# Kernel tuning notes

Measured on AMD Instinct MI355X. Metric: run time of the kernel, lower is better.

The kernel has to match this reference:

```python
import jax
import jax.numpy as jnp
from jax import lax
import numpy as np

D_MODEL = 2048
BATCH = 4
SEQ = 2048
DEPTH = 1

HEAD_DIM = 128
NSA_HEADS = 8
NSA_KV_HEADS = 2
NSA_GROUP = NSA_HEADS // NSA_KV_HEADS
CMP_BLOCK = 32
CMP_STRIDE = 16
CMP_HIDDEN = 256
SEL_BLOCK = 64
SEL_TOP = 8
WINDOW = 512
MLA_HEADS = 8
MLA_Q_RANK = 384
MLA_KV_RANK = 256
MLA_NOPE_DIM = 128
MLA_ROPE_DIM = 64
MLA_V_DIM = 128
ROPE_THETA = 10000.0
D_FF = 5632
Q_BLOCK = 128
EPS = 1e-6
NEG = -1e30
FORCE_SCORE = 1e4

NSA_WIDTH = NSA_HEADS * HEAD_DIM
MLA_WIDTH = MLA_HEADS * MLA_V_DIM
MIX_WIDTH = NSA_WIDTH + MLA_WIDTH
NSA_KV_WIDTH = NSA_KV_HEADS * HEAD_DIM
MLA_QK_DIM = MLA_NOPE_DIM + MLA_ROPE_DIM
IN_SPLITS = (NSA_WIDTH,) + (NSA_KV_WIDTH,) * 6 + (NSA_HEADS * 3, MLA_Q_RANK, MLA_KV_RANK, MLA_ROPE_DIM)
IN_DIM = sum(IN_SPLITS)


def rms_norm(x, g):
    xf = x.astype(jnp.float32)
    y = xf * lax.rsqrt(jnp.mean(xf * xf, axis=-1, keepdims=True) + EPS)
    return (y * g.astype(jnp.float32)).astype(x.dtype)


def swiglu(x, w_gate, w_up, w_down):
    return (jax.nn.silu(x @ w_gate) * (x @ w_up)) @ w_down


def masked_softmax(scores, mask):
    s = jnp.where(mask, scores.astype(jnp.float32), NEG)
    p = jax.nn.softmax(s, axis=-1)
    return jnp.where(mask, p, 0.0)


def alibi_slopes(n):
    return 2.0 ** (-8.0 * jnp.arange(1, n + 1, dtype=jnp.float32) / n)


def rope(x, pos):
    half = x.shape[-1] // 2
    inv = ROPE_THETA ** (-jnp.arange(half, dtype=jnp.float32) / half)
    ang = pos.astype(jnp.float32)[:, None] * inv[None, :]
    cos = jnp.cos(ang)[None, :, None, :]
    sin = jnp.sin(ang)[None, :, None, :]
    x1 = x[..., :half].astype(jnp.float32)
    x2 = x[..., half:].astype(jnp.float32)
    return jnp.concatenate([x1 * cos - x2 * sin, x2 * cos + x1 * sin], axis=-1).astype(x.dtype)


def compress_blocks(kv, cmp_idx, pos_emb, w1, w2):
    B = kv.shape[0]
    n_cmp = cmp_idx.shape[0]
    blocks = kv[:, cmp_idx] + pos_emb[None, None, :, None, :]
    flat = blocks.transpose(0, 1, 3, 2, 4).reshape(B, n_cmp, NSA_KV_HEADS, CMP_BLOCK * HEAD_DIM)
    return jax.nn.gelu(flat @ w1) @ w2


def nsa_mixer(q, k_cmp, v_cmp, k_sel, v_sel, k_win, v_win, gates, q_gain, k_gains,
              cmp_pos_k, cmp_w1_k, cmp_w2_k, cmp_pos_v, cmp_w1_v, cmp_w2_v):
    B, S = q.shape[0], q.shape[1]
    H, G, R, D = NSA_HEADS, NSA_KV_HEADS, NSA_GROUP, HEAD_DIM
    slopes = alibi_slopes(H).reshape(G, R)
    scale = D ** -0.5
    q = rms_norm(q.reshape(B, S, H, D), q_gain).reshape(B, S, G, R, D)
    gates = gates.reshape(B, S, G, R, 3)

    n_cmp = (S - CMP_BLOCK) // CMP_STRIDE + 1
    cmp_idx = np.arange(n_cmp)[:, None] * CMP_STRIDE + np.arange(CMP_BLOCK)[None, :]
    kc = rms_norm(compress_blocks(k_cmp.reshape(B, S, G, D), cmp_idx, cmp_pos_k, cmp_w1_k, cmp_w2_k), k_gains[0])
    vc = compress_blocks(v_cmp.reshape(B, S, G, D), cmp_idx, cmp_pos_v, cmp_w1_v, cmp_w2_v)
    cmp_end = jnp.asarray(cmp_idx[:, -1], jnp.int32)
    cmp_centre = jnp.asarray(cmp_idx[:, 0] + 0.5 * (CMP_BLOCK - 1), jnp.float32)

    n_sel = S // SEL_BLOCK
    top = min(SEL_TOP, n_sel)
    sel_start_np = np.arange(n_sel) * SEL_BLOCK
    overlap = jnp.asarray((cmp_idx[:, :1] < sel_start_np[None, :] + SEL_BLOCK)
                          & (cmp_idx[:, -1:] >= sel_start_np[None, :]), jnp.float32)
    sel_start = jnp.asarray(sel_start_np, jnp.int32)
    ks = rms_norm(k_sel.reshape(B, S, G, D), k_gains[1])
    ks_blocks = ks.reshape(B, n_sel, SEL_BLOCK, G, D).transpose(0, 3, 1, 2, 4)
    vs_blocks = v_sel.reshape(B, n_sel, SEL_BLOCK, G, D).transpose(0, 3, 1, 2, 4)
    bi = jnp.arange(B)[:, None, None, None]
    gi = jnp.arange(G)[None, :, None, None]

    kw = rms_norm(k_win.reshape(B, S, G, D), k_gains[2])
    kw_pad = jnp.pad(kw, ((0, 0), (WINDOW, 0), (0, 0), (0, 0)))
    vw_pad = jnp.pad(v_win.reshape(B, S, G, D), ((0, 0), (WINDOW, 0), (0, 0), (0, 0)))
    n_win = WINDOW + Q_BLOCK

    def block(qb):
        q0 = qb * Q_BLOCK
        t = q0 + jnp.arange(Q_BLOCK)
        qq = lax.dynamic_slice_in_dim(q, q0, Q_BLOCK, axis=1)
        gb = lax.dynamic_slice_in_dim(gates, q0, Q_BLOCK, axis=1)

        dist_c = t[:, None].astype(jnp.float32) - cmp_centre[None, :]
        s_c = jnp.einsum('bqgrd,bngd->bgrqn', qq, kc) * scale - slopes[:, :, None, None] * dist_c
        p_c = masked_softmax(s_c, cmp_end[None, :] <= t[:, None])
        o_c = jnp.einsum('bgrqn,bngd->bqgrd', p_c.astype(vc.dtype), vc)

        imp = jnp.einsum('bgrqn,ns->bgqs', p_c, overlap)
        blk = jnp.arange(n_sel)
        forced = (blk[None, :] == 0) | (blk[None, :] == t[:, None] // SEL_BLOCK)
        future = sel_start[None, :] > t[:, None]
        imp = jnp.where(future, NEG, jnp.where(forced, FORCE_SCORE, imp))
        _, idx = lax.top_k(imp, top)
        kg = ks_blocks[bi, gi, idx].reshape(B, G, Q_BLOCK, top * SEL_BLOCK, D)
        vg = vs_blocks[bi, gi, idx].reshape(B, G, Q_BLOCK, top * SEL_BLOCK, D)
        s_pos = (idx[..., None] * SEL_BLOCK + jnp.arange(SEL_BLOCK)).reshape(B, G, Q_BLOCK, top * SEL_BLOCK)
        dist_s = t[None, None, :, None] - s_pos
        s_s = (jnp.einsum('bqgrd,bgqkd->bgrqk', qq, kg) * scale
               - slopes[None, :, :, None, None] * dist_s[:, :, None].astype(jnp.float32))
        p_s = masked_softmax(s_s, (dist_s >= 0)[:, :, None])
        o_s = jnp.einsum('bgrqk,bgqkd->bqgrd', p_s.astype(vg.dtype), vg)

        kwb = lax.dynamic_slice_in_dim(kw_pad, q0, n_win, axis=1)
        vwb = lax.dynamic_slice_in_dim(vw_pad, q0, n_win, axis=1)
        w_pos = q0 - WINDOW + jnp.arange(n_win)
        dist_w = t[:, None] - w_pos[None, :]
        m_w = (w_pos[None, :] >= 0) & (dist_w >= 0) & (dist_w < WINDOW)
        s_w = (jnp.einsum('bqgrd,bkgd->bgrqk', qq, kwb) * scale
               - slopes[:, :, None, None] * dist_w.astype(jnp.float32))
        p_w = masked_softmax(s_w, m_w)
        o_w = jnp.einsum('bgrqk,bkgd->bqgrd', p_w.astype(vwb.dtype), vwb)

        return gb[..., 0:1] * o_c + gb[..., 1:2] * o_s + gb[..., 2:3] * o_w

    out = lax.map(block, jnp.arange(S // Q_BLOCK))
    return out.transpose(1, 0, 2, 3, 4, 5).reshape(B, S, NSA_WIDTH)


def mla_mixer(c_q, c_kv, k_rope, q_a_gain, w_uq, kv_a_gain, w_ukv, q_gain, k_gain):
    B, S = c_q.shape[0], c_q.shape[1]
    Hm = MLA_HEADS
    pos = jnp.arange(S)
    q = (rms_norm(c_q, q_a_gain) @ w_uq).reshape(B, S, Hm, MLA_QK_DIM)
    kv = (rms_norm(c_kv, kv_a_gain) @ w_ukv).reshape(B, S, Hm, MLA_NOPE_DIM + MLA_V_DIM)
    k_nope, v = kv[..., :MLA_NOPE_DIM], kv[..., MLA_NOPE_DIM:]
    k = jnp.concatenate([k_nope, jnp.broadcast_to(k_rope[:, :, None, :], (B, S, Hm, MLA_ROPE_DIM))], axis=-1)
    q = rms_norm(q, q_gain)
    k = rms_norm(k, k_gain)
    q = jnp.concatenate([q[..., :MLA_NOPE_DIM], rope(q[..., MLA_NOPE_DIM:], pos)], axis=-1)
    k = jnp.concatenate([k[..., :MLA_NOPE_DIM], rope(k[..., MLA_NOPE_DIM:], pos)], axis=-1)
    scale = MLA_QK_DIM ** -0.5

    def block(qb):
        q0 = qb * Q_BLOCK
        t = q0 + jnp.arange(Q_BLOCK)
        qq = lax.dynamic_slice_in_dim(q, q0, Q_BLOCK, axis=1)
        s = jnp.einsum('bqhd,bkhd->bhqk', qq, k) * scale
        p = masked_softmax(s, pos[None, :] <= t[:, None])
        return jnp.einsum('bhqk,bkhd->bqhd', p.astype(v.dtype), v)

    out = lax.map(block, jnp.arange(S // Q_BLOCK))
    return out.transpose(1, 0, 2, 3, 4).reshape(B, S, MLA_WIDTH)


def setup_inputs(seed: int = 0) -> dict:
    key = jax.random.key(seed)
    keys = iter(jax.random.split(key, 40))

    def dense(shape, fan_in):
        return jax.random.normal(next(keys), (DEPTH,) + shape, jnp.float32) * fan_in ** -0.5

    def gain(shape):
        return 1.0 + 0.02 * jax.random.normal(next(keys), (DEPTH,) + shape, jnp.float32)

    def small(shape):
        return 0.1 * jax.random.normal(next(keys), (DEPTH,) + shape, jnp.float32)

    x = jax.random.normal(next(keys), (BATCH, SEQ, D_MODEL), jnp.float32)
    return {
        "x": x,
        "ffn1_norm": gain((D_MODEL,)),
        "ffn1_w_gate": dense((D_MODEL, D_FF), D_MODEL),
        "ffn1_w_up": dense((D_MODEL, D_FF), D_MODEL),
        "ffn1_w_down": dense((D_FF, D_MODEL), D_FF),
        "mix_norm": gain((D_MODEL,)),
        "w_in": dense((D_MODEL, IN_DIM), D_MODEL),
        "nsa_q_norm": gain((HEAD_DIM,)),
        "nsa_k_norm": gain((3, HEAD_DIM)),
        "nsa_cmp_pos_k": small((CMP_BLOCK, HEAD_DIM)),
        "nsa_cmp_w1_k": dense((CMP_BLOCK * HEAD_DIM, CMP_HIDDEN), CMP_BLOCK * HEAD_DIM),
        "nsa_cmp_w2_k": dense((CMP_HIDDEN, HEAD_DIM), CMP_HIDDEN),
        "nsa_cmp_pos_v": small((CMP_BLOCK, HEAD_DIM)),
        "nsa_cmp_w1_v": dense((CMP_BLOCK * HEAD_DIM, CMP_HIDDEN), CMP_BLOCK * HEAD_DIM),
        "nsa_cmp_w2_v": dense((CMP_HIDDEN, HEAD_DIM), CMP_HIDDEN),
        "mla_q_a_norm": gain((MLA_Q_RANK,)),
        "mla_w_uq": dense((MLA_Q_RANK, MLA_HEADS * MLA_QK_DIM), MLA_Q_RANK),
        "mla_kv_a_norm": gain((MLA_KV_RANK,)),
        "mla_w_ukv": dense((MLA_KV_RANK, MLA_HEADS * (MLA_NOPE_DIM + MLA_V_DIM)), MLA_KV_RANK),
        "mla_q_norm": gain((MLA_QK_DIM,)),
        "mla_k_norm": gain((MLA_QK_DIM,)),
        "out_norm_nsa": gain((NSA_WIDTH,)),
        "out_norm_mla": gain((MLA_WIDTH,)),
        "w_out": dense((MIX_WIDTH, D_MODEL), MIX_WIDTH),
        "ffn2_norm": gain((D_MODEL,)),
        "ffn2_w_gate": dense((D_MODEL, D_FF), D_MODEL),
        "ffn2_w_up": dense((D_MODEL, D_FF), D_MODEL),
        "ffn2_w_down": dense((D_FF, D_MODEL), D_FF),
    }


def reference(x, ffn1_norm, ffn1_w_gate, ffn1_w_up, ffn1_w_down, mix_norm, w_in,
              nsa_q_norm, nsa_k_norm, nsa_cmp_pos_k, nsa_cmp_w1_k, nsa_cmp_w2_k,
              nsa_cmp_pos_v, nsa_cmp_w1_v, nsa_cmp_w2_v,
              mla_q_a_norm, mla_w_uq, mla_kv_a_norm, mla_w_ukv, mla_q_norm, mla_k_norm,
              out_norm_nsa, out_norm_mla, w_out,
              ffn2_norm, ffn2_w_gate, ffn2_w_up, ffn2_w_down):
    offsets = [int(v) for v in np.cumsum(IN_SPLITS)[:-1]]
    for l in range(DEPTH):
        h = rms_norm(x, ffn1_norm[l])
        x = x + 0.5 * swiglu(h, ffn1_w_gate[l], ffn1_w_up[l], ffn1_w_down[l])

        h = rms_norm(x, mix_norm[l])
# ... rest of the reference not shown
```

## Files before the change

kernel.hip:

```cpp
#include <hip/hip_runtime.h>
#include <hip/hip_cooperative_groups.h>
#include <cstdio>
#include <cstdint>
namespace cg = cooperative_groups;

#ifndef MK_ONE_LAUNCH
#define MK_ONE_LAUNCH 1
#endif
#ifndef MK_NO_CG
#define MK_NO_CG 2
#endif

#define DI __device__ __forceinline__
typedef unsigned short bf16_t;
typedef short bf16x8 __attribute__((ext_vector_type(8)));
typedef float f32x4 __attribute__((ext_vector_type(4)));
typedef float f32x2 __attribute__((ext_vector_type(2)));
typedef unsigned u32x4 __attribute__((ext_vector_type(4)));
typedef unsigned u32x2 __attribute__((ext_vector_type(2)));

constexpr int NB = 4, SEQ = 2048, DM = 2048, T = NB * SEQ, DFF = 5632;
constexpr int NPROJ = 3328;
constexpr int PC_Q = 0, PC_KCMP = 1024, PC_VCMP = 1280, PC_KSEL = 1536, PC_VSEL = 1792, PC_KWIN = 2048, PC_VWIN = 2304,
              PC_CQ = 2560, PC_KROPE = 2944, PC_GATE = 3008, PC_CKV = 3072;
// ... 780 lines not shown
#pragma unroll
        for (int d = 0; d < 4; ++d) o[d] = f32x16{};
        int jt = qt >= 8 ? qt - 8 : 0;
        LOADKV(kb, vb, 64 * jt);
        for (;;) {
            __syncthreads(); WRITEKV();
            if (jt < qt) LOADKV(kb, vb, 64 * (jt + 1));
            __syncthreads();
            const int lo = t - 511 - 64 * jt - 4 * hi, hiB = t - 64 * jt - 4 * hi + 1;
            f32x16 p0, p1; bias_init(p0, p1, cs * (float)(64 * jt - q0 + 4 * hi), cs);
            tile128(p0, p1, o, m, l, c1, K_lds, vb0, qr, __any(lo > 0 || hiB < 64) != 0, lo, hiB, al_l, r32, hi);
            if (jt == qt) break;
            ++jt;
        }
        scale_rows(o, g2 / l, al_l, r32, hi);
#pragma unroll
        for (int r = 0; r < 16; ++r) { unsigned lo_ = olane; asm volatile("" : "+v"(lo_)); float* op_ = (float*)((char*)otw + (lo_ + (unsigned)(((r & 3) + 8 * (r >> 2)) * 4096)));
#pragma unroll
            for (int d0 = 0; d0 < 4; ++d0) op_[d0 * 32] = o[d0][r]; }
    }
    }
    if constexpr (PART == 0) return;
    {
        const bf16_t* kc = KC + ((size_t)b * 2 + g) * 128 * 128; const bf16_t* vc = VC + ((size_t)b * 2 + g) * 128 * 128;
        const bool two = qt >= 16;
        const int nvalid = (t >= 31) ? ((t - 31) / 16 + 1) : 0;
        float m = -1e30f, l = 0.f;
#pragma unroll
        for (int d = 0; d < 4; ++d) o[d] = f32x16{};
        float mv[2][8], lv[2][8];
        LOADKV(kc, vc, 0); __syncthreads(); WRITEKV(); if (two) LOADKV(kc, vc, 64); __syncthreads();
        {   f32x16 p0, p1; bias_init(p0, p1, cs * (16.f * (4 * hi) + 15.5f - (float)q0), cs * 16.f);
            qkt128(p0, p1, K_lds, r32, hi, qr); mask_range(p0, p1, 0, nvalid - 4 * hi);
            float alpha; softmax_tile(p0, p1, m, l, c1, alpha);
#pragma unroll
            for (int j = 0; j < 4; ++j) { mv[0][j] = (p0[4 * j] + p0[4 * j + 1]) + (p0[4 * j + 2] + p0[4 * j + 3]); lv[0][j] = p0[4 * j + 3];
                                          mv[0][4 + j] = (p1[4 * j] + p1[4 * j + 1]) + (p1[4 * j + 2] + p1[4 * j + 3]); lv[0][4 + j] = p1[4 * j + 3]; }
            bf16x8 pa0, pa1, pa2, pa3; pack_p(p0, p1, pa0, pa1, pa2, pa3); SBAR(); pv_tile(o, vb0, pa0, pa1, pa2, pa3); }
        if (two) {
            __syncthreads(); WRITEKV(); __syncthreads();
            f32x16 p0, p1; bias_init(p0, p1, cs * (16.f * (64 + 4 * hi) + 15.5f - (float)q0), cs * 16.f);
            qkt128(p0, p1, K_lds, r32, hi, qr); mask_range(p0, p1, 0, nvalid - 64 - 4 * hi);
            float alpha; softmax_tile(p0, p1, m, l, c1, alpha);
            if (__any(alpha < 1.f)) scale_rows(o, alpha, al_l, r32, hi);
#pragma unroll
            for (int j = 0; j < 8; ++j) { mv[0][j] *= alpha; lv[0][j] *= alpha; }
#pragma unroll
            for (int j = 0; j < 4; ++j) { mv[1][j] = (p0[4 * j] + p0[4 * j + 1]) + (p0[4 * j + 2] + p0[4 * j + 3]); lv[1][j] = p0[4 * j + 3];
                                          mv[1][4 + j] = (p1[4 * j] + p1[4 * j + 1]) + (p1[4 * j + 2] + p1[4 * j + 3]); lv[1][4 + j] = p1[4 * j + 3]; }
            bf16x8 pa0, pa1, pa2, pa3; pack_p(p0, p1, pa0, pa1, pa2, pa3); SBAR(); pv_tile(o, vb0, pa0, pa1, pa2, pa3);
        } else {
#pragma unroll
            for (int j = 0; j < 8; ++j) { mv[1][j] = 0.f; lv[1][j] = 0.f; }
        }
        LOADKV(KS + ((size_t)b * 2 + g) * SEQ * 128, VS + ((size_t)b * 2 + g) * SEQ * 128, 0);
        const float inv = l > 0.f ? 1.0f / l : 0.f;
        const int R = hr * 64 + tok;
#pragma unroll
        for (int ti = 0; ti < 2; ++ti)
#pragma unroll
            for (int hf = 0; hf < 2; ++hf)
#pragma unroll
                for (int j = 0; j < 4; ++j) { const int s = 2 * j + hi + 8 * hf + 16 * ti; MAIN[R * 33 + s] = mv[ti][4 * hf + j] * inv; LAST[R * 33 + s] = lv[ti][4 * hf + j] * inv; }
        scale_rows(o, g0 * inv, al_l, r32, hi);
        {   float tmp[16][4];
#pragma unroll
            for (int r = 0; r < 16; ++r) { unsigned lo_ = olane; asm volatile("" : "+v"(lo_)); const float* op_ = (const float*)((const char*)otw + (lo_ + (unsigned)(((r & 3) + 8 * (r >> 2)) * 4096)));
#pragma unroll
                for (int d0 = 0; d0 < 4; ++d0) tmp[r][d0] = op_[d0 * 32]; }
#pragma unroll
            for (int r = 0; r < 16; ++r) { unsigned lo_ = olane; asm volatile("" : "+v"(lo_)); float* op_ = (float*)((char*)otw + (lo_ + (unsigned)(((r & 3) + 8 * (r >> 2)) * 4096)));
#pragma unroll
                for (int d0 = 0; d0 < 4; ++d0) op_[d0 * 32] = tmp[r][d0] + o[d0][r]; } }
    }
    __syncthreads();
    {
        const int tok2 = tid & 63, sg = tid >> 6, t2 = q0 + tok2;
#pragma unroll
        for (int i = 0; i < 4; ++i) { const int s = sg * 4 + i; float imp = 0.f;
#pragma unroll
            for (int rr = 0; rr < 4; ++rr) { imp += MAIN[(rr * 64 + tok2) * 33 + s]; if (s > 0) imp += LAST[(rr * 64 + tok2) * 33 + s - 1]; }
            const bool forced = (s == 0) || (s == qt), future = (64 * s > t2);
            IMP[tok2 * 33 + s] = future ? -1e30f : (forced ? 1e4f : imp); }
        __syncthreads();
        unsigned nib = 0u;
#pragma unroll
        for (int i = 0; i < 4; ++i) { const int s = sg * 4 + i; const float v = IMP[tok2 * 33 + s]; int rank = 0;
            for (int s2 = 0; s2 < 32; ++s2) { const float ov = IMP[tok2 * 33 + s2]; rank += (ov > v || (ov == v && s2 < s)) ? 1 : 0; }
            nib |= (rank < 8 ? 1u : 0u) << i; }
        SELB[tok2 * 8 + sg] = (unsigned char)nib;
        __syncthreads();
    }
    unsigned mymask = 0u;
    { const u32x2 wv = *(const u32x2*)(SELB + tok * 8);
#pragma unroll
      for (int k = 0; k < 4; ++k) { mymask |= ((wv.x >> (8 * k)) & 0xfu) << (4 * k); mymask |= ((wv.y >> (8 * k)) & 0xfu) << (16 + 4 * k); } }
    if (hr == 0 && hi == 0) atomicOr(ANY, mymask);
    __syncthreads();
    {
        const bf16_t* kb = KS + ((size_t)b * 2 + g) * SEQ * 128; const bf16_t* vb = VS + ((size_t)b * 2 + g) * SEQ * 128;
        unsigned rem = *ANY & (qt == 31 ? 0xffffffffu : ((1u << (qt + 1)) - 1u));
        rem = __builtin_amdgcn_readfirstlane(rem);
        float m = -1e30f, l = 0.f;
#pragma unroll
        for (int d = 0; d < 4; ++d) o[d] = f32x16{};
        int s = 0; rem &= rem - 1u;
        for (;;) {
            __syncthreads(); WRITEKV();
            const int sn = rem ? __builtin_ctz(rem) : -1;
            if (sn >= 0) { rem &= rem - 1u; LOADKV(kb, vb, 64 * sn); }
            __syncthreads();
            const bool sel = (mymask >> s) & 1u;
            const int hiB = sel ? (s == qt ? tok - 4 * hi + 1 : 64) : 0;
            if (__any(hiB > 0)) {
            f32x16 p0, p1; bias_init(p0, p1, cs * (float)(64 * s - q0 + 4 * hi), cs);
            tile128(p0, p1, o, m, l, c1, K_lds, vb0, qr, __any(hiB < 64) != 0, 0, hiB, al_l, r32, hi); }
            if (sn < 0) break;
            s = sn;
        }
        scale_rows(o, g1 / l, al_l, r32, hi);
        {   float tmp[16][4];
#pragma unroll
            for (int r = 0; r < 16; ++r) { unsigned lo_ = olane; asm volatile("" : "+v"(lo_)); const float* op_ = (const float*)((const char*)otw + (lo_ + (unsigned)(((r & 3) + 8 * (r >> 2)) * 4096)));
#pragma unroll
                for (int d0 = 0; d0 < 4; ++d0) tmp[r][d0] = op_[d0 * 32]; }
#pragma unroll
            for (int r = 0; r < 16; ++r)
#pragma unroll
                for (int d0 = 0; d0 < 4; ++d0) o[d0][r] += tmp[r][d0]; }
    }
    {
        {   float* sp = SSO + ((size_t)b * SEQ + q0 + th * 32) * 16 + h;
#pragma unroll
            for (int r = 0; r < 16; ++r) { float q = (o[0][r] * o[0][r] + o[1][r] * o[1][r]) + (o[2][r] * o[2][r] + o[3][r] * o[3][r]);
                q += __shfl_xor(q, 1); q += __shfl_xor(q, 2); q += __shfl_xor(q, 4); q += __shfl_xor(q, 8); q += __shfl_xor(q, 16);
                if (r32 == 0) sp[(size_t)crow(r, hi) * 16] = q; } }
        bf16_t* Ow = Hout + ((size_t)b * SEQ + q0 + th * 32) * DM + h * 128;
#pragma unroll
        for (int r = 0; r < 16; ++r) { unsigned lo_ = (unsigned)((4 * hi) * DM + r32) * 2u; asm volatile("" : "+v"(lo_)); char* op_ = (char*)Ow + (lo_ + (unsigned)(((r & 3) + 8 * (r >> 2)) * DM * 2));
#pragma unroll
            for (int d0 = 0; d0 < 4; ++d0) { const float v = o[d0][r]; const float vn = __shfl_xor(v, 1);
                if ((r32 & 1) == 0) *(unsigned*)(op_ + d0 * 64) = cvtpk(v, vn); } }
    }
    __syncthreads();
#undef LOADKV
#undef WRITEKV
}

DI void mla_unit(char* lds, int b, int h, int qb, const bf16_t* QM, const bf16_t* KM, const bf16_t* VM, const float* qgain, const float* ropet, float* SSO, bf16_t* Hout) {
    int tid = threadIdx.x; asm volatile("" : "+v"(tid));
    const int wid = __builtin_amdgcn_readfirstlane(tid >> 6), lane = tid & 63, r32 = lane & 31, hi = lane >> 5;
    const int q0 = qb * 256, w0 = q0 + wid * 32, t = w0 + r32;
    const size_t row = (size_t)b * SEQ + t;
    char* V_lds = lds + L_V; char* K_lds = lds + L_K; char* KR_lds = lds + L_KR; float* al_l = (float*)(lds + L_WS) + wid * 64;
    const int sr = tid >> 4, sc = (tid & 15) * 8, vst0 = v_st(sr, sc), vst1 = v_st(32 + sr, sc);
    const int kr_ = tid >> 3, c8 = tid & 7, kws = KSWZ(kr_, c8 * 16), krs = kr_ * 128 + ((c8 ^ ((kr_ >> 1) & 7)) << 4);
    const int vb0 = (int)(uintptr_t)V_lds + v_rd_base(lane);
    bf16x8 qr[12];
#pragma unroll
    for (int d0 = 0; d0 < 12; ++d0) qr[d0] = *(const bf16x8*)(QM + row * 1536 + h * 192 + d0 * 16 + hi * 8);
    {
        float ssq = 0.f;
#pragma unroll
        for (int d0 = 0; d0 < 12; ++d0)
#pragma unroll
            for (int j = 0; j < 8; ++j) { const float v = bf2f((bf16_t)qr[d0][j]); ssq = fmaf(v, v, ssq); }
        { auto rr = __builtin_amdgcn_permlane32_swap(__float_as_uint(ssq), __float_as_uint(ssq), false, false); ssq = __uint_as_float(rr[0]) + __uint_as_float(rr[1]); }
        const float rq = 1.0f / sqrtf(ssq * (1.0f / 192.0f) + EPS);
#pragma unroll
        for (int d0 = 0; d0 < 8; ++d0) { const f32x4 ga = *(const f32x4*)(qgain + d0 * 16 + hi * 8), gb = *(const f32x4*)(qgain + d0 * 16 + hi * 8 + 4);
            u32x4 w; w.x = cvtpk(bf2f((bf16_t)qr[d0][0]) * rq * ga[0], bf2f((bf16_t)qr[d0][1]) * rq * ga[1]); w.y = cvtpk(bf2f((bf16_t)qr[d0][2]) * rq * ga[2], bf2f((bf16_t)qr[d0][3]) * rq * ga[3]);
            w.z = cvtpk(bf2f((bf16_t)qr[d0][4]) * rq * gb[0], bf2f((bf16_t)qr[d0][5]) * rq * gb[1]); w.w = cvtpk(bf2f((bf16_t)qr[d0][6]) * rq * gb[2], bf2f((bf16_t)qr[d0][7]) * rq * gb[3]);
            qr[d0] = *reinterpret_cast<bf16x8*>(&w); }
#pragma unroll
        for (int dd = 0; dd < 2; ++dd) {
            const int i0 = 16 * dd + 8 * hi; const float* rp = ropet + ((size_t)t * 32 + i0) * 2; float o1[8], o2[8];
#pragma unroll
            for (int e = 0; e < 2; ++e) { const f32x4 g1 = *(const f32x4*)(qgain + 128 + i0 + 4 * e), g2 = *(const f32x4*)(qgain + 160 + i0 + 4 * e), cs0 = *(const f32x4*)(rp + 8 * e), cs1 = *(const f32x4*)(rp + 8 * e + 4);
#pragma unroll
                for (int j = 0; j < 4; ++j) { const float a = bf2f((bf16_t)qr[8 + dd][4 * e + j]) * rq * g1[j], c = bf2f((bf16_t)qr[10 + dd][4 * e + j]) * rq * g2[j];
                    const float co = j < 2 ? cs0[2 * j] : cs1[2 * (j - 2)], si = j < 2 ? cs0[2 * j + 1] : cs1[2 * (j - 2) + 1];
                    o1[4 * e + j] = a * co - c * si; o2[4 * e + j] = c * co + a * si; } }
            u32x4 w1, w2; w1.x = cvtpk(o1[0], o1[1]); w1.y = cvtpk(o1[2], o1[3]); w1.z = cvtpk(o1[4], o1[5]); w1.w = cvtpk(o1[6], o1[7]);
            w2.x = cvtpk(o2[0], o2[1]); w2.y = cvtpk(o2[2], o2[3]); w2.z = cvtpk(o2[4], o2[5]); w2.w = cvtpk(o2[6], o2[7]);
            qr[8 + dd] = *reinterpret_cast<bf16x8*>(&w1); qr[10 + dd] = *reinterpret_cast<bf16x8*>(&w2); }
    }
    const float c1 = 0.07216878364870322f * 1.4426950408889634f;
    const bf16_t* kb = KM + ((size_t)b * 8 + h) * SEQ * 192; const bf16_t* vb = VM + ((size_t)b * 8 + h) * SEQ * 128;
    bf16x8 st_k0, st_k1, st_k2, st_v0, st_v1;
#define LOADKV(k0) do { const bf16_t* kp_ = kb + (size_t)((k0) + kr_) * 192 + c8 * 8; st_k0 = *(const bf16x8*)kp_; st_k1 = *(const bf16x8*)(kp_ + 64); st_k2 = *(const bf16x8*)(kp_ + 128); \
                        st_v0 = *(const bf16x8*)(vb + (size_t)((k0) + sr) * 128 + sc); st_v1 = *(const bf16x8*)(vb + (size_t)((k0) + 32 + sr) * 128 + sc); } while (0)
#define WRITEKV() do { *(bf16x8*)(K_lds + kws) = st_k0; *(bf16x8*)(K_lds + kws + 128) = st_k1; *(bf16x8*)(KR_lds + krs) = st_k2; *(bf16x8*)(V_lds + vst0) = st_v0; *(bf16x8*)(V_lds + vst1) = st_v1; } while (0)
    float m = -1e30f, l = 0.f; f32x16 o[4];
#pragma unroll
    for (int d = 0; d < 4; ++d) o[d] = f32x16{};
    const int ntile = 4 * qb + 4;
    LOADKV(0);
    for (int jt = 0; jt < ntile; ++jt) {
        __syncthreads(); WRITEKV();
        if (jt + 1 < ntile) LOADKV(64 * (jt + 1));
        __syncthreads();
        if (64 * jt <= w0 + 31) {
            f32x16 p0 = f32x16{}, p1 = f32x16{};
            qkt128(p0, p1, K_lds, r32, hi, qr); qkt_rope(p0, p1, KR_lds, r32, hi, qr + 8);
            if (64 * jt + 63 > w0) mask_range(p0, p1, -4096, t - 64 * jt - 4 * hi + 1);
            float alpha; softmax_tile(p0, p1, m, l, c1, alpha);
            if (__any(alpha < 1.f)) scale_rows(o, alpha, al_l, r32, hi);
            bf16x8 pa0, pa1, pa2, pa3; pack_p(p0, p1, pa0, pa1, pa2, pa3); SBAR();
            pv_tile(o, vb0, pa0, pa1, pa2, pa3);
        }
    }
    scale_rows(o, 1.0f / l, al_l, r32, hi);
    {
        {   float* sp = SSO + ((size_t)b * SEQ + w0) * 16 + 8 + h;
#pragma unroll
            for (int r = 0; r < 16; ++r) { float q = (o[0][r] * o[0][r] + o[1][r] * o[1][r]) + (o[2][r] * o[2][r] + o[3][r] * o[3][r]);
                q += __shfl_xor(q, 1); q += __shfl_xor(q, 2); q += __shfl_xor(q, 4); q += __shfl_xor(q, 8); q += __shfl_xor(q, 16);
                if (r32 == 0) sp[(size_t)crow(r, hi) * 16] = q; } }
        bf16_t* Ow = Hout + ((size_t)b * SEQ + w0) * DM + 1024 + h * 128;
#pragma unroll
        for (int r = 0; r < 16; ++r) { unsigned lo_ = (unsigned)((4 * hi) * DM + r32) * 2u; asm volatile("" : "+v"(lo_)); char* op_ = (char*)Ow + (lo_ + (unsigned)(((r & 3) + 8 * (r >> 2)) * DM * 2));
#pragma unroll
            for (int d0 = 0; d0 < 4; ++d0) { const float v = o[d0][r]; const float vn = __shfl_xor(v, 1);
                if ((r32 & 1) == 0) *(unsigned*)(op_ + d0 * 64) = cvtpk(v, vn); } }
    }
    __syncthreads();
#undef LOADKV
#undef WRITEKV
}
#undef KSWZ
#undef SBAR
}

#define XB_TMO      128
#define XB_XCNT(j)  (256  + 64 * (j))
#define XB_XSUB(j)  (1280 + 64 * (j))
#define XB_XGEN(j)  (2304 + 64 * (j))
#define XB_TOP      3328
#define XB_TOPGEN   3392
#define XB2_XSUB(j) (3456 + 64 * (j))
#define XB2_TOP     4480
#define XB2_DONE    4544
#define XB_SET(i)   (3456 + 1152 * ((i) - 2))
#define XCD_BAR_WORDS 6912
#define XB_XCCTAB   6912
#define XB_SPIN_CAP (1u << 18)
#define LAS __attribute__((address_space(3)))
DI unsigned xb_ld(unsigned* p)              { return __hip_atomic_load(p, __ATOMIC_RELAXED, __HIP_MEMORY_SCOPE_AGENT); }
DI unsigned xb_add(unsigned* p, unsigned v) { return __hip_atomic_fetch_add(p, v, __ATOMIC_RELAXED, __HIP_MEMORY_SCOPE_AGENT); }
DI unsigned xb_xcc_id() { return (unsigned)__builtin_amdgcn_s_getreg((3 << 11) | 20) & 0xFu; }
#define XB_SPIN(cond, bar) do { unsigned _sp = 0; while (cond) { __builtin_amdgcn_s_sleep(1); \
    if ((++_sp & 255u) == 0u) { if (xb_ld(&(bar)[XB_TMO])) break; if (_sp > XB_SPIN_CAP) { atomicAdd(&(bar)[XB_TMO], 1u); break; } } } } while (0)
struct XcdBarrier { unsigned* bar; unsigned x; volatile LAS unsigned* st; };
DI XcdBarrier xcd_barrier_post(unsigned* bar, volatile LAS unsigned* st) {
    XcdBarrier b; b.bar = bar; b.x = xb_xcc_id(); b.st = st;
    if (threadIdx.x == 0) (void)xb_add(&bar[XB_XCNT(b.x)], 1u);
    return b;
}
DI void xcd_barrier_complete(unsigned* bar, unsigned x, unsigned& nloc, unsigned& nx) {
    const unsigned G = gridDim.x * gridDim.y * gridDim.z;
    unsigned sum, cnt, mine, sp = 0u;
    for (;;) {
        sum = 0u; cnt = 0u; mine = 0u;
#pragma unroll
        for (unsigned j = 0; j < 16; ++j) { const unsigned c = xb_ld(&bar[XB_XCNT(j)]); sum += c; cnt += (c > 0u) ? 1u : 0u; mine = (j == x) ? c : mine; }
        if (sum == G) break;
        __builtin_amdgcn_s_sleep(1);
        if ((++sp & 255u) == 0u) { if (xb_ld(&bar[XB_TMO])) break; if (sp > XB_SPIN_CAP) { atomicAdd(&bar[XB_TMO], 1u); break; } }
    }
    nloc = mine > 0u ? mine : 1u; nx = cnt > 0u ? cnt : 1u;
}
DI void xcd_barrier(const XcdBarrier& b) {
    asm volatile("s_waitcnt vmcnt(0)" ::: "memory");
    __syncthreads();
    if (threadIdx.x == 0) {
        unsigned* bar = b.bar;
        __builtin_amdgcn_s_waitcnt(0);
        unsigned nloc = b.st[0], nx = b.st[1];
        if (nloc == 0u) { xcd_barrier_complete(bar, b.x, nloc, nx); b.st[0] = nloc; b.st[1] = nx; }
        const unsigned old = xb_add(&bar[XB_XSUB(b.x)], 1u);
        const unsigned gen = old / nloc;
        if (old + 1u == (gen + 1u) * nloc) {
            __builtin_amdgcn_fence(__ATOMIC_RELEASE, "agent");
            asm volatile("s_waitcnt vmcnt(0)" ::: "memory");
            const unsigned og = xb_add(&bar[XB_TOP], 1u);
            const unsigned tg = og / nx;
            if (og + 1u == (tg + 1u) * nx) xb_add(&bar[XB_TOPGEN], 1u);
            else XB_SPIN(xb_ld(&bar[XB_TOPGEN]) == tg, bar);
            __builtin_amdgcn_fence(__ATOMIC_ACQUIRE, "agent");
            xb_add(&bar[XB_XGEN(b.x)], 1u);
            asm volatile("s_waitcnt vmcnt(0)" ::: "memory");
        } else {
            XB_SPIN(xb_ld(&bar[XB_XGEN(b.x)]) == gen, bar);
            __builtin_amdgcn_fence(__ATOMIC_ACQUIRE, "agent");
            asm volatile("s_waitcnt vmcnt(0)" ::: "memory");
        }
    }
    __syncthreads();
}

DI void xcd_barrier_local(const XcdBarrier& b) {
    asm volatile("s_waitcnt vmcnt(0)" ::: "memory");
    __syncthreads();
    if (threadIdx.x == 0) {
        unsigned* bar = b.bar;
        __builtin_amdgcn_s_waitcnt(0);
        unsigned nloc = b.st[0], nx = b.st[1];
        if (nloc == 0u) { xcd_barrier_complete(bar, b.x, nloc, nx); b.st[0] = nloc; b.st[1] = nx; }
        const unsigned old = xb_add(&bar[XB_XSUB(b.x)], 1u);
        const unsigned gen = old / nloc;
        if (old + 1u == (gen + 1u) * nloc) xb_add(&bar[XB_XGEN(b.x)], 1u);
        else XB_SPIN(xb_ld(&bar[XB_XGEN(b.x)]) == gen, bar);
        __builtin_amdgcn_fence(__ATOMIC_ACQUIRE, "agent");
        asm volatile("s_waitcnt vmcnt(0)" ::: "memory");
    }
    __syncthreads();
}
DI bool xcd_groups_local(unsigned* barw, int G) {
    int ok = (G == 256) ? 1 : 0;
    if (ok && threadIdx.x < 256) ok = (xb_ld(&barw[XB_XCCTAB + threadIdx.x]) == xb_ld(&barw[XB_XCCTAB + (threadIdx.x & 7)])) ? 1 : 0;
    return __syncthreads_and(ok) != 0;
}
DI void xcd_arrive_s(const XcdBarrier& b, int base) {
    asm volatile("s_waitcnt vmcnt(0)" ::: "memory");
    __syncthreads();
    if (threadIdx.x == 0) {
        unsigned* bar = b.bar;
        __builtin_amdgcn_s_waitcnt(0);
        unsigned nloc = b.st[0], nx = b.st[1];
        if (nloc == 0u) { xcd_barrier_complete(bar, b.x, nloc, nx); b.st[0] = nloc; b.st[1] = nx; }
        const unsigned old = xb_add(&bar[base + 64 * b.x], 1u);
        if (old + 1u == nloc) {
            __builtin_amdgcn_fence(__ATOMIC_RELEASE, "agent");
            asm volatile("s_waitcnt vmcnt(0)" ::: "memory");
            const unsigned og = xb_add(&bar[base + 1024], 1u);
            if (og + 1u == nx) xb_add(&bar[base + 1088], 1u);
            asm volatile("s_waitcnt vmcnt(0)" ::: "memory");
        }
    }
}
DI void xcd_wait_flag(unsigned* bar, int base, bool acquire) {
    if (threadIdx.x == 0) {
        XB_SPIN(xb_ld(&bar[base + 1088]) == 0u, bar);
        if (acquire) { __builtin_amdgcn_fence(__ATOMIC_ACQUIRE, "agent"); asm volatile("s_waitcnt vmcnt(0)" ::: "memory"); }
    }
    __syncthreads();
}
DI void xcd_arrive2(const XcdBarrier& b) { xcd_arrive_s(b, XB_SET(2)); }
DI void xcd_wait_s(const XcdBarrier& b, int base, bool acquire) { xcd_wait_flag(b.bar, base, acquire); }
static_assert(XB_SET(2) == 3456, "nsa_unit waits on set 2");

struct P6Order {
    const bf16_t *cq, *wuq, *ckv, *wukv, *kcmp, *vcmp, *w1k, *w1v; int G, c;
    DI void four(int f, pg8::Unit& u) const {
        if (f < 256) { const int pm = f >> 3, pn = f & 7; u.A = (const char*)(ckv + (size_t)pm * 256 * 256); u.B = (const char*)(wukv + (size_t)pn * 256 * 256);
            u.pm = pm; u.pn = pn; u.aux = 0; u.type = 1; }
        else { const int e = f - 256, pm = e & 1, sp = (e >> 1) & 15, g = (e >> 5) & 1, kv = e >> 6;
            u.A = (const char*)((kv ? vcmp : kcmp) + (size_t)g * NB * SEQ * 128 + (size_t)pm * 256 * 2048 + sp * 256); u.B = (const char*)((kv ? w1v : w1k) + sp * 256);
            u.pm = pm; u.pn = 0; u.aux = (kv * 2 + g) * NSPLIT + sp; u.type = 2; }
    }
    DI void qunit(int j, pg8::Unit& u) const { const int pm = j / 6, pn = j - 6 * pm; u.A = (const char*)(cq + (size_t)pm * 256 * 384); u.B = (const char*)(wuq + (size_t)pn * 256 * 384);
        u.pm = pm; u.pn = pn; u.aux = 0; u.type = 0; }
    DI bool next(int i, pg8::Unit& u) const {
        if (G == 256) {
            if (c < 192) { if (i == 0) { qunit(c, u); return true; } if (i == 1) { four(64 + c, u); return true; } return false; }
            if (i > 2) return false; four((i == 0 ? 0 : (i == 1 ? 256 : 320)) + (c - 192), u); return true;
        }
        const int L = i * G + c; if (L >= 576) return false;
        if (L < 192) qunit(L, u); else four(L - 192, u); return true;
    }
};
struct CmpOrder {
    const bf16_t *kcmp, *vcmp, *w1k, *w1v; int G, c;
    DI bool next(int i, pg8::Unit& u) const {
        const int L = i * G + c; if (L >= 8 * NSPLIT) return false;
        const int pm = L & 1, sp = (L >> 1) % NSPLIT, g = (L / (2 * NSPLIT)) & 1, kv = L / (4 * NSPLIT);
        u.A = (const char*)((kv ? vcmp : kcmp) + (size_t)g * NB * SEQ * 128 + (size_t)pm * 256 * 2048 + sp * (4096 / NSPLIT));
        u.B = (const char*)((kv ? w1v : w1k) + sp * (4096 / NSPLIT)); u.pm = pm; u.pn = 0; u.aux = (kv * 2 + g) * NSPLIT + sp; return true;
    }
};
struct CmpFinalize {
// ... 379 lines not shown
```

Baseline: 1.101 ms.

## Double-buffer MLA K/V tiles via direct global-to-LDS loads

```diff
diff --git a/kernel.hip b/kernel.hip
--- a/kernel.hip
+++ b/kernel.hip
@@ -956,10 +956,15 @@
     const int wid = __builtin_amdgcn_readfirstlane(tid >> 6), lane = tid & 63, r32 = lane & 31, hi = lane >> 5;
     const int q0 = qb * 256, w0 = q0 + wid * 32, t = w0 + r32;
     const size_t row = (size_t)b * SEQ + t;
-    char* V_lds = lds + L_V; char* K_lds = lds + L_K; char* KR_lds = lds + L_KR; float* al_l = (float*)(lds + L_WS) + wid * 64;
-    const int sr = tid >> 4, sc = (tid & 15) * 8, vst0 = v_st(sr, sc), vst1 = v_st(32 + sr, sc);
-    const int kr_ = tid >> 3, c8 = tid & 7, kws = KSWZ(kr_, c8 * 16), krs = kr_ * 128 + ((c8 ^ ((kr_ >> 1) & 7)) << 4);
+    constexpr int MV = 0, MK = 2 * 16384, MKR = MK + 2 * 16384, MWS = MKR + 2 * 8192;
+    char* V_lds = lds + MV; char* K_lds = lds + MK; char* KR_lds = lds + MKR; float* al_l = (float*)(lds + MWS) + wid * 64;
     const int vb0 = (int)(uintptr_t)V_lds + v_rd_base(lane);
+    unsigned gK[2], gV[2], gR;
+#pragma unroll
+    for (int u = 0; u < 2; ++u) { const int ch = wid + 8 * u;
+        { const int rw = 4 * ch + (lane >> 4), c = (lane & 15) ^ (rw & 7); gK[u] = (unsigned)(rw * 192 + c * 8) * 2u; }
+        { const int g = 64 * ch + lane, blk = g >> 5, w = g & 31, kk = ((blk >> 2) << 3) | (w >> 2), k = (kk & ~0xC) | ((kk & 4) << 1) | ((kk & 8) >> 1), c = (blk & 3) * 32 + (w & 3) * 8; gV[u] = (unsigned)(k * 128 + c) * 2u; } }
+    { const int rw = 8 * wid + (lane >> 3), c = (lane & 7) ^ ((rw >> 1) & 7); gR = (unsigned)(rw * 192 + 128 + c * 8) * 2u; }
     bf16x8 qr[12];
 #pragma unroll
     for (int d0 = 0; d0 < 12; ++d0) qr[d0] = *(const bf16x8*)(QM + row * 1536 + h * 192 + d0 * 16 + hi * 8);
@@ -991,29 +996,33 @@
     }
     const float c1 = 0.07216878364870322f * 1.4426950408889634f;
     const bf16_t* kb = KM + ((size_t)b * 8 + h) * SEQ * 192; const bf16_t* vb = VM + ((size_t)b * 8 + h) * SEQ * 128;
-    bf16x8 st_k0, st_k1, st_k2, st_v0, st_v1;
-#define LOADKV(k0) do { const bf16_t* kp_ = kb + (size_t)((k0) + kr_) * 192 + c8 * 8; st_k0 = *(const bf16x8*)kp_; st_k1 = *(const bf16x8*)(kp_ + 64); st_k2 = *(const bf16x8*)(kp_ + 128); \
-                        st_v0 = *(const bf16x8*)(vb + (size_t)((k0) + sr) * 128 + sc); st_v1 = *(const bf16x8*)(vb + (size_t)((k0) + 32 + sr) * 128 + sc); } while (0)
-#define WRITEKV() do { *(bf16x8*)(K_lds + kws) = st_k0; *(bf16x8*)(K_lds + kws + 128) = st_k1; *(bf16x8*)(KR_lds + krs) = st_k2; *(bf16x8*)(V_lds + vst0) = st_v0; *(bf16x8*)(V_lds + vst1) = st_v1; } while (0)
+    PG8_LAS unsigned char* const ldsp = (PG8_LAS unsigned char*)lds;
+#define DMAKV(k0, bf_) do { const char* kg_ = (const char*)(kb + (size_t)(k0) * 192); const char* vg_ = (const char*)(vb + (size_t)(k0) * 128); \
+        _Pragma("unroll") for (int u_ = 0; u_ < 2; ++u_) { \
+            __builtin_amdgcn_global_load_lds((const unsigned*)(kg_ + gK[u_]), (PG8_LAS unsigned*)(ldsp + MK + (bf_) * 16384 + (wid + 8 * u_) * 1024), 16, 0, 0); \
+            __builtin_amdgcn_global_load_lds((const unsigned*)(vg_ + gV[u_]), (PG8_LAS unsigned*)(ldsp + MV + (bf_) * 16384 + (wid + 8 * u_) * 1024), 16, 0, 0); } \
+        __builtin_amdgcn_global_load_lds((const unsigned*)(kg_ + gR), (PG8_LAS unsigned*)(ldsp + MKR + (bf_) * 8192 + wid * 1024), 16, 0, 0); } while (0)
     float m = -1e30f, l = 0.f; f32x16 o[4];
 #pragma unroll
     for (int d = 0; d < 4; ++d) o[d] = f32x16{};
     const int ntile = 4 * qb + 4;
-    LOADKV(0);
+    __syncthreads();
+    DMAKV(0, 0);
     for (int jt = 0; jt < ntile; ++jt) {
-        __syncthreads(); WRITEKV();
-        if (jt + 1 < ntile) LOADKV(64 * (jt + 1));
-        __syncthreads();
+        const int bf = jt & 1;
+        asm volatile("s_waitcnt vmcnt(0)" ::: "memory"); __builtin_amdgcn_s_barrier(); asm volatile("" ::: "memory");
+        if (jt + 1 < ntile) DMAKV(64 * (jt + 1), bf ^ 1);
         if (64 * jt <= w0 + 31) {
             f32x16 p0 = f32x16{}, p1 = f32x16{};
-            qkt128(p0, p1, K_lds, r32, hi, qr); qkt_rope(p0, p1, KR_lds, r32, hi, qr + 8);
+            qkt128(p0, p1, K_lds + bf * 16384, r32, hi, qr); qkt_rope(p0, p1, KR_lds + bf * 8192, r32, hi, qr + 8);
             if (64 * jt + 63 > w0) mask_range(p0, p1, -4096, t - 64 * jt - 4 * hi + 1);
             float alpha; softmax_tile(p0, p1, m, l, c1, alpha);
             if (__any(alpha < 1.f)) scale_rows(o, alpha, al_l, r32, hi);
             bf16x8 pa0, pa1, pa2, pa3; pack_p(p0, p1, pa0, pa1, pa2, pa3); SBAR();
-            pv_tile(o, vb0, pa0, pa1, pa2, pa3);
-        }
-    }
+            pv_tile(o, vb0 + bf * 16384, pa0, pa1, pa2, pa3);
+        }
+    }
+#undef DMAKV
     scale_rows(o, 1.0f / l, al_l, r32, hi);
     {
         {   float* sp = SSO + ((size_t)b * SEQ + w0) * 16 + 8 + h;
@@ -1029,8 +1038,6 @@
                 if ((r32 & 1) == 0) *(unsigned*)(op_ + d0 * 64) = cvtpk(v, vn); } }
     }
     __syncthreads();
-#undef LOADKV
-#undef WRITEKV
 }
 #undef KSWZ
 #undef SBAR
```

Result: no change. 1.095 ms (-0.5%).
